# Performance work log

Hardware: AMD Instinct MI355X
Metric: run time of the kernel (lower is better)

## Reference

```python
"""Hybrid decoder layer with parallel head groups (Hymba-style integration).

One pre-RMSNorm, one combined input projection whose output columns are partitioned
between two token mixers that read the same normalised input:
  A: causal sliding-window grouped-query attention (window 128) with learned per-head
     attention sinks (gpt-oss style), banded 128-query blocks.
  B: causal dilated sliding-window attention (LongNet mixture of dilations): every B head
     evaluates the (window, dilation) patterns (128,1), (512,4), (2048,16). Keys at
     distances 0, d, 2d, ..., window are gathered by stride (sequence regrouped into
     stride-d subsequences) and the three pattern outputs are combined with weights
     proportional to their softmax denominators.
Both mixers use QK-norm and partial rotary (first quarter of head dims, theta 5e5).
Head-group outputs are concatenated and mapped by one output projection, followed by a
pre-RMSNorm squared-ReLU MLP.

Inputs:  x (BATCH, SEQ, D_MODEL) float32, positions (BATCH, SEQ) int32, per-layer
         parameters stacked on a leading DEPTH axis.
Output:  (BATCH, SEQ, D_MODEL).
"""
import jax, jax.numpy as jnp
from jax import lax

D_MODEL = 1024
BATCH = 32
SEQ = 2048
DEPTH = 1

HEAD_DIM = 64
N_HEADS_A = 8
N_KV_HEADS_A = 2
GROUP_A = N_HEADS_A // N_KV_HEADS_A
N_HEADS_B = 8
WINDOW_A = 128
DILATED_PATTERNS = ((128, 1), (512, 4), (2048, 16))
ROPE_THETA = 500000.0
ROPE_DIM = HEAD_DIM // 4
D_FF = 4 * D_MODEL
BLOCK = 128
EPS = 1e-6

WIDTH_QA = N_HEADS_A * HEAD_DIM
WIDTH_KA = N_KV_HEADS_A * HEAD_DIM
WIDTH_B = N_HEADS_B * HEAD_DIM
MIX_WIDTH = WIDTH_QA + WIDTH_B
PROJ_WIDTH = WIDTH_QA + 2 * WIDTH_KA + 3 * WIDTH_B
SPLITS = (WIDTH_QA,
          WIDTH_QA + WIDTH_KA,
          WIDTH_QA + 2 * WIDTH_KA,
          WIDTH_QA + 2 * WIDTH_KA + WIDTH_B,
          WIDTH_QA + 2 * WIDTH_KA + 2 * WIDTH_B)


def rms_norm(t, gain):
    t32 = t.astype(jnp.float32)
    y = t32 * lax.rsqrt(jnp.mean(t32 * t32, axis=-1, keepdims=True) + EPS)
    return (y * gain.astype(jnp.float32)).astype(t.dtype)


def rope_tables(positions):
    inv_freq = ROPE_THETA ** (-(jnp.arange(0, ROPE_DIM, 2, dtype=jnp.float32) / ROPE_DIM))
    ang = positions.astype(jnp.float32)[..., None] * inv_freq
    return jnp.cos(ang)[:, :, None, :], jnp.sin(ang)[:, :, None, :]


def apply_partial_rope(t, cos, sin):
    rot = t[..., :ROPE_DIM].astype(jnp.float32)
    x1, x2 = rot[..., :ROPE_DIM // 2], rot[..., ROPE_DIM // 2:]
    r = jnp.concatenate([x1 * cos - x2 * sin, x2 * cos + x1 * sin], axis=-1)
    return jnp.concatenate([r.astype(t.dtype), t[..., ROPE_DIM:]], axis=-1)


def banded_attention(q, k, v, max_dist, sinks=None):
    """Causal banded attention: query t sees keys s with 0 <= t - s <= max_dist (<= BLOCK).
    q (N, L, Hkv, G, D); k, v (N, L, Hkv, D); sinks (Hkv, G) or None.
    Returns out (N, L, Hkv, G, D) and log-sum-exp of scores (N, L, Hkv, G) (sink excluded)."""
    n, L, hkv, g, dh = q.shape
    nb = -(-L // BLOCK)
    pad = nb * BLOCK - L
    q = jnp.pad(q, ((0, 0), (0, pad), (0, 0), (0, 0), (0, 0)))
    kv_pad = ((0, 0), (BLOCK, pad), (0, 0), (0, 0))
    kb = jnp.pad(k, kv_pad).reshape(n, nb + 1, BLOCK, hkv, dh)
    vb = jnp.pad(v, kv_pad).reshape(n, nb + 1, BLOCK, hkv, dh)
    kw = jnp.concatenate([kb[:, :-1], kb[:, 1:]], axis=2)
    vw = jnp.concatenate([vb[:, :-1], vb[:, 1:]], axis=2)
    qb = q.reshape(n, nb, BLOCK, hkv, g, dh)
    s = jnp.einsum('nbqhgd,nbkhd->nbhgqk', qb, kw,
                   preferred_element_type=jnp.float32) * (dh ** -0.5)
    qi = jnp.arange(BLOCK)[:, None]
    kj = jnp.arange(2 * BLOCK)[None, :]
    dist = BLOCK + qi - kj
    band = (dist >= 0) & (dist <= max_dist)
    blk = jnp.arange(nb)[:, None, None]
    mask = band[None] & ((blk > 0) | (kj[None] >= BLOCK))
    s = jnp.where(mask[:, None, None], s, -jnp.inf)
    m = jnp.max(s, axis=-1)
    if sinks is not None:
        sink = sinks.astype(jnp.float32)[:, :, None]
        m = jnp.maximum(m, sink)
    p = jnp.exp(s - m[..., None])
    den = jnp.sum(p, axis=-1)
    lse = m + jnp.log(den)
    if sinks is not None:
        den = den + jnp.exp(sink - m)
    p = p / den[..., None]
    o = jnp.einsum('nbhgqk,nbkhd->nbqhgd', p.astype(v.dtype), vw)
    o = o.reshape(n, nb * BLOCK, hkv, g, dh)[:, :L]
    lse = jnp.transpose(lse, (0, 1, 4, 2, 3)).reshape(n, nb * BLOCK, hkv, g)[:, :L]
    return o, lse


def dilated_attention(q, k, v):
    """Causal LongNet-style mixture of dilated sliding windows. q, k, v (B, S, H, D)."""
    b, s, h, dh = q.shape
    outs, lses = [], []
    for window, dil in DILATED_PATTERNS:
        sub = s // dil
        def to_sub(t):
            return t.reshape(b, sub, dil, h, dh).transpose(0, 2, 1, 3, 4).reshape(b * dil, sub, h, dh)
        o, lse = banded_attention(to_sub(q)[:, :, :, None], to_sub(k), to_sub(v), window // dil)
        outs.append(o[:, :, :, 0].reshape(b, dil, sub, h, dh).transpose(0, 2, 1, 3, 4).reshape(b, s, h, dh))
        lses.append(lse[..., 0].reshape(b, dil, sub, h).transpose(0, 2, 1, 3).reshape(b, s, h))
    wts = jax.nn.softmax(jnp.stack(lses, axis=0), axis=0)
    out = sum(wts[i][..., None] * outs[i].astype(jnp.float32) for i in range(len(outs)))
    return out.astype(q.dtype)


def setup_inputs(seed: int = 0) -> dict:
    key = jax.random.key(seed)
    ks = jax.random.split(key, 14)
    f32 = jnp.float32
    x = jax.random.normal(ks[0], (BATCH, SEQ, D_MODEL), f32)
    offsets = jax.random.randint(ks[1], (BATCH, 1), 0, 4096, dtype=jnp.int32)
    positions = offsets + jnp.arange(SEQ, dtype=jnp.int32)[None, :]
    gain = lambda k, n: 1.0 + 0.1 * jax.random.normal(k, (DEPTH, n), f32)
    return {
        "x": x,
        "positions": positions,
        "attn_norm_gain": gain(ks[2], D_MODEL),
        "w_in": jax.random.normal(ks[3], (DEPTH, D_MODEL, PROJ_WIDTH), f32) * D_MODEL ** -0.5,
        "q_norm_a": gain(ks[4], HEAD_DIM),
        "k_norm_a": gain(ks[5], HEAD_DIM),
        "sinks_a": 0.5 * jax.random.normal(ks[6], (DEPTH, N_HEADS_A), f32),
        "q_norm_b": gain(ks[7], HEAD_DIM),
        "k_norm_b": gain(ks[8], HEAD_DIM),
        "w_out": jax.random.normal(ks[9], (DEPTH, MIX_WIDTH, D_MODEL), f32) * MIX_WIDTH ** -0.5,
        "mlp_norm_gain": gain(ks[10], D_MODEL),
        "w_up": jax.random.normal(ks[11], (DEPTH, D_MODEL, D_FF), f32) * D_MODEL ** -0.5,
        "w_down": jax.random.normal(ks[12], (DEPTH, D_FF, D_MODEL), f32) * D_FF ** -0.5,
    }


def reference(x, positions, attn_norm_gain, w_in, q_norm_a, k_norm_a, sinks_a,
              q_norm_b, k_norm_b, w_out, mlp_norm_gain, w_up, w_down):
    b, s, _ = x.shape
    cos, sin = rope_tables(positions)
    h = x
    for layer in range(DEPTH):
        hn = rms_norm(h, attn_norm_gain[layer])
        proj = hn @ w_in[layer]
        qa, ka, va, qb, kb, vb = jnp.split(proj, SPLITS, axis=-1)
        qa = qa.reshape(b, s, N_HEADS_A, HEAD_DIM)
        ka = ka.reshape(b, s, N_KV_HEADS_A, HEAD_DIM)
        va = va.reshape(b, s, N_KV_HEADS_A, HEAD_DIM)
        qb = qb.reshape(b, s, N_HEADS_B, HEAD_DIM)
        kb = kb.reshape(b, s, N_HEADS_B, HEAD_DIM)
        vb = vb.reshape(b, s, N_HEADS_B, HEAD_DIM)
        qa = apply_partial_rope(rms_norm(qa, q_norm_a[layer]), cos, sin)
        ka = apply_partial_rope(rms_norm(ka, k_norm_a[layer]), cos, sin)
        qb = apply_partial_rope(rms_norm(qb, q_norm_b[layer]), cos, sin)
        kb = apply_partial_rope(rms_norm(kb, k_norm_b[layer]), cos, sin)
        oa, _ = banded_attention(qa.reshape(b, s, N_KV_HEADS_A, GROUP_A, HEAD_DIM), ka, va,
                                 WINDOW_A - 1, sinks_a[layer].reshape(N_KV_HEADS_A, GROUP_A))
        ob = dilated_attention(qb, kb, vb)
        mix = jnp.concatenate([oa.reshape(b, s, WIDTH_QA), ob.reshape(b, s, WIDTH_B)], axis=-1)
        h = h + mix @ w_out[layer]
        hn = rms_norm(h, mlp_norm_gain[layer])
        h = h + jnp.square(jax.nn.relu(hn @ w_up[layer])) @ w_down[layer]
    return h
```

## Files before the change

kernel.hip:

```cpp
#include <hip/hip_runtime.h>
#include <cstdio>
#include <cstdint>

#ifndef MK_N_LAUNCHES
#define MK_N_LAUNCHES 1
#endif
#ifndef REPEAT_MASK
#define REPEAT_MASK 0
#endif
#ifndef PROBE_MODE
#define PROBE_MODE 0
#endif
#define REP(k) for (int rep_ = 0; rep_ < 1 + ((REPEAT_MASK >> (k)) & 1); ++rep_)

namespace pg8 {
#define PG8_LAS __attribute__((address_space(3)))
typedef unsigned short bf16_t;
typedef short bf16x8 __attribute__((ext_vector_type(8)));
typedef float f32x4 __attribute__((ext_vector_type(4)));
typedef unsigned u32x4 __attribute__((ext_vector_type(4)));
constexpr int BM = 256, BK = 64, HALF = 128, HTB = HALF * BK * 2  , STAGE_BYTES = 8 * HTB, NXCD = 8, WGM = 8;

__host__ __device__ __forceinline__ int lds_byte(int r, int c) { const int st = (r >> 4) * 2 + (c >> 5), rr = r & 15, cc = c & 31, ob = rr * 64 + cc * 2; return st * 1024 + (ob ^ (((ob >> 9) & 1) << 5)); }
__host__ __device__ __forceinline__ void stage_rc(int b, int& R, int& C) { const int st = b / 1024, sb = b % 1024, swz = sb ^ (((sb >> 9) & 1) << 5); R = (st >> 1) * 16 + swz / 64; C = (st & 1) * 32 + (swz % 64) / 2; }
// ... 264 lines not shown
typedef unsigned short bf16;
typedef unsigned v4u __attribute__((ext_vector_type(4)));
typedef float f32x4 __attribute__((ext_vector_type(4)));
typedef GAS unsigned gu32;
#define RLX_AGENT __ATOMIC_RELAXED, __HIP_MEMORY_SCOPE_AGENT
#define LDS_WAIT() asm volatile("s_waitcnt lgkmcnt(0)" ::: "memory")
#define VM_WAIT() asm volatile("s_waitcnt vmcnt(0)" ::: "memory")
__device__ __forceinline__ unsigned f2bf(float f) { unsigned u = __builtin_bit_cast(unsigned, f); return (u + 0x7fffu + ((u >> 16) & 1u)) >> 16; }
__device__ __forceinline__ unsigned pk2(float lo, float hi) { return f2bf(lo) | (f2bf(hi) << 16); }
__device__ __forceinline__ float bf_lo(unsigned u) { return __uint_as_float(u << 16); }
__device__ __forceinline__ float bf_hi(unsigned u) { return __uint_as_float(u & 0xffff0000u); }

#define XB_TMO      128
#define XB_XCNT(j)  (256  + 64 * (j))
#define XB_XSUB(j)  (1280 + 64 * (j))
#define XB_XGEN(j)  (2304 + 64 * (j))
#define XB_TOP      3328
#define XB_TOPGEN   3392
#define XCD_BAR_WORDS 3456
#define XB_SPIN_CAP (1u << 18)

__device__ __forceinline__ unsigned xb_ld(unsigned* p)              { return __hip_atomic_load(p, __ATOMIC_RELAXED, __HIP_MEMORY_SCOPE_AGENT); }
__device__ __forceinline__ unsigned xb_add(unsigned* p, unsigned v) { return __hip_atomic_fetch_add(p, v, __ATOMIC_RELAXED, __HIP_MEMORY_SCOPE_AGENT); }
__device__ __forceinline__ unsigned xb_xcc_id() { return (unsigned)__builtin_amdgcn_s_getreg((3 << 11) | 20) & 0xFu; }
#define XB_SPIN(cond, bar) do { unsigned _sp = 0; while (cond) { __builtin_amdgcn_s_sleep(1); \
    if ((++_sp & 255u) == 0u) { if (xb_ld(&(bar)[XB_TMO])) break; if (_sp > XB_SPIN_CAP) { atomicAdd(&(bar)[XB_TMO], 1u); break; } } } } while (0)

struct XcdBarrier { unsigned* bar; unsigned x; volatile LAS unsigned* st; };

__device__ __forceinline__ XcdBarrier xcd_barrier_post(unsigned* bar, volatile LAS unsigned* st) {
    XcdBarrier b; b.bar = bar; b.x = xb_xcc_id(); b.st = st;
    if (threadIdx.x == 0) (void)xb_add(&bar[XB_XCNT(b.x)], 1u);
    return b;
}
__device__ __forceinline__ void xcd_barrier_complete(unsigned* bar, unsigned x, unsigned& nloc, unsigned& nx) {
    const unsigned G = gridDim.x * gridDim.y * gridDim.z;
    unsigned sum, cnt, mine, sp = 0u;
    for (;;) {
        sum = 0u; cnt = 0u; mine = 0u;
#pragma unroll
        for (unsigned j = 0; j < 16; ++j) { const unsigned c = xb_ld(&bar[XB_XCNT(j)]); sum += c; cnt += (c > 0u) ? 1u : 0u; mine = (j == x) ? c : mine; }
        if (sum == G) break;
        __builtin_amdgcn_s_sleep(1);
        if ((++sp & 255u) == 0u) { if (xb_ld(&bar[XB_TMO])) break; if (sp > XB_SPIN_CAP) { atomicAdd(&bar[XB_TMO], 1u); break; } }
    }
    nloc = mine > 0u ? mine : 1u; nx = cnt > 0u ? cnt : 1u;
}
__device__ __forceinline__ void xcd_barrier(const XcdBarrier& b) {
    asm volatile("s_waitcnt vmcnt(0)" ::: "memory");
    __syncthreads();
    if (threadIdx.x == 0) {
        unsigned* bar = b.bar;
        __builtin_amdgcn_s_waitcnt(0);
        unsigned nloc = b.st[0], nx = b.st[1];
        if (nloc == 0u) { xcd_barrier_complete(bar, b.x, nloc, nx); b.st[0] = nloc; b.st[1] = nx; }
        const unsigned old = xb_add(&bar[XB_XSUB(b.x)], 1u);
        const unsigned gen = old / nloc;
        if (old + 1u == (gen + 1u) * nloc) {
            __builtin_amdgcn_fence(__ATOMIC_RELEASE, "agent");
            asm volatile("s_waitcnt vmcnt(0)" ::: "memory");
            const unsigned og = xb_add(&bar[XB_TOP], 1u);
            const unsigned tg = og / nx;
            if (og + 1u == (tg + 1u) * nx) xb_add(&bar[XB_TOPGEN], 1u);
            else XB_SPIN(xb_ld(&bar[XB_TOPGEN]) == tg, bar);
            __builtin_amdgcn_fence(__ATOMIC_ACQUIRE, "agent");
            xb_add(&bar[XB_XGEN(b.x)], 1u);
            asm volatile("s_waitcnt vmcnt(0)" ::: "memory");
        } else {
            XB_SPIN(xb_ld(&bar[XB_XGEN(b.x)]) == gen, bar);
            __builtin_amdgcn_fence(__ATOMIC_ACQUIRE, "agent");
            asm volatile("s_waitcnt vmcnt(0)" ::: "memory");
        }
    }
    __syncthreads();
}

__device__ __forceinline__ float wave_sum(float v) {
#pragma unroll
    for (int o = 1; o < 64; o <<= 1) v += __shfl_xor(v, o);
    return v;
}
__device__ __forceinline__ float wave_max(float v) {
#pragma unroll
    for (int o = 1; o < 64; o <<= 1) v = __builtin_fmaxf(v, __shfl_xor(v, o));
    return v;
}
__device__ __forceinline__ void p0_transpose_item(const float* W, int K, int N, bf16* WT, const float* gk, LAS float* scr, int item, int lane) {
    const int nblk = N / 32, kb = item / nblk, nb = item % nblk, k0 = 64 * kb, n0 = 32 * nb;
    float wv[32];
#pragma unroll
    for (int i = 0; i < 32; ++i) wv[i] = W[(size_t)(k0 + 2 * i + (lane >> 5)) * N + n0 + (lane & 31)];
    if (gk) {
#pragma unroll
        for (int i = 0; i < 32; ++i) wv[i] *= gk[k0 + 2 * i + (lane >> 5)]; }
#pragma unroll
    for (int i = 0; i < 32; ++i) scr[(2 * i + (lane >> 5)) * 33 + (lane & 31)] = wv[i];
    LDS_WAIT(); asm volatile("" ::: "memory");
    const int c = lane & 7;
#pragma unroll
    for (int j = 0; j < 4; ++j) { const int n = (lane >> 3) + 8 * j; const LAS float* s = scr + (8 * c) * 33 + n;
        v4u o; o.x = pk2(s[0 * 33], s[1 * 33]); o.y = pk2(s[2 * 33], s[3 * 33]); o.z = pk2(s[4 * 33], s[5 * 33]); o.w = pk2(s[6 * 33], s[7 * 33]);
        *(GAS v4u*)(WT + (size_t)(n0 + n) * K + k0 + 8 * c) = o; }
    LDS_WAIT(); asm volatile("" ::: "memory");
}
template <int NR>
__device__ __forceinline__ void rms_rows_to_bf16(const float* xrow, const float* gain, bf16* orow, int lane) {
    f32x4 v[NR][4]; float s[NR];
#pragma unroll
    for (int r = 0; r < NR; ++r) { const GAS f32x4* xr = (const GAS f32x4*)(xrow + (size_t)r * D) + lane;
#pragma unroll
        for (int j = 0; j < 4; ++j) v[r][j] = __builtin_nontemporal_load(xr + 64 * j); }
    const GAS f32x4* gr = (const GAS f32x4*)gain + lane;
    f32x4 gg[4];
#pragma unroll
    for (int j = 0; j < 4; ++j) gg[j] = gr[64 * j];
#pragma unroll
    for (int r = 0; r < NR; ++r) { s[r] = 0.f;
#pragma unroll
        for (int j = 0; j < 4; ++j) s[r] += (v[r][j].x * v[r][j].x + v[r][j].y * v[r][j].y) + (v[r][j].z * v[r][j].z + v[r][j].w * v[r][j].w); }
#pragma unroll
    for (int o = 1; o < 64; o <<= 1) {
#pragma unroll
        for (int r = 0; r < NR; ++r) s[r] += __shfl_xor(s[r], o); }
#pragma unroll
    for (int r = 0; r < NR; ++r) { const float rstd = __builtin_amdgcn_rsqf(s[r] * (1.f / D) + RMS_EPS);
        GAS unsigned long long* o8 = (GAS unsigned long long*)(orow + (size_t)r * D) + lane;
#pragma unroll
        for (int j = 0; j < 4; ++j) { const f32x4 y = v[r][j] * rstd * gg[j];
            o8[64 * j] = (unsigned long long)pk2(y.x, y.y) | ((unsigned long long)pk2(y.z, y.w) << 32); } }
}

__device__ __forceinline__ void attn_naive(const bf16* PROJ, bf16* MIX, const float* gqa, const float* gka, const float* gqb, const float* gkb, const float* sinks, int gtid, int nthr) {
    float mqa = 0.f, mka = 0.f, mqb = 0.f, mkb = 0.f;
    for (int d = 0; d < HD; ++d) { mqa = __builtin_fmaxf(mqa, __builtin_fabsf(gqa[d])); mka = __builtin_fmaxf(mka, __builtin_fabsf(gka[d])); mqb = __builtin_fmaxf(mqb, __builtin_fabsf(gqb[d])); mkb = __builtin_fmaxf(mkb, __builtin_fabsf(gkb[d])); }
    const float shiftA = pg8::C2 * 64.f * mqa * mka, shiftB = pg8::C2 * 64.f * mqb * mkb;
    for (long item = gtid; item < (long)M * 16; item += nthr) {
        const int hh = (int)(item / M), m = (int)(item % M), t = m & (SEQ - 1), rowbase = m - t;
        const bool isA = hh < 8; const int h = hh & 7;
        const int qcol = isA ? COL_QA + h * 64 : COL_QB + h * 64, kcol = isA ? COL_KA + (h >> 2) * 64 : COL_KB + h * 64, vcol = isA ? COL_VA + (h >> 2) * 64 : COL_VB + h * 64;
        const float shift = isA ? shiftA : shiftB;
        float q[64], o[64]; float l = 0.f;
        { const v4u* qp = (const v4u*)(PROJ + (size_t)m * NPROJ + qcol);
#pragma unroll
          for (int c = 0; c < 8; ++c) { const v4u u = qp[c]; q[8 * c + 0] = bf_lo(u.x); q[8 * c + 1] = bf_hi(u.x); q[8 * c + 2] = bf_lo(u.y); q[8 * c + 3] = bf_hi(u.y); q[8 * c + 4] = bf_lo(u.z); q[8 * c + 5] = bf_hi(u.z); q[8 * c + 6] = bf_lo(u.w); q[8 * c + 7] = bf_hi(u.w); } }
#pragma unroll
        for (int d = 0; d < 64; ++d) o[d] = 0.f;
#define KEY(srow, wgt) do { const v4u* kp = (const v4u*)(PROJ + (size_t)(rowbase + (srow)) * NPROJ + kcol); float sc = 0.f; \
        _Pragma("unroll") for (int c = 0; c < 8; ++c) { const v4u u = kp[c]; sc += q[8 * c + 0] * bf_lo(u.x) + q[8 * c + 1] * bf_hi(u.x) + q[8 * c + 2] * bf_lo(u.y) + q[8 * c + 3] * bf_hi(u.y) + q[8 * c + 4] * bf_lo(u.z) + q[8 * c + 5] * bf_hi(u.z) + q[8 * c + 6] * bf_lo(u.w) + q[8 * c + 7] * bf_hi(u.w); } \
        const float p = (wgt) * __builtin_amdgcn_exp2f(sc - shift); l += p; const v4u* vp = (const v4u*)(PROJ + (size_t)(rowbase + (srow)) * NPROJ + vcol); \
        _Pragma("unroll") for (int c = 0; c < 8; ++c) { const v4u u = vp[c]; o[8 * c + 0] += p * bf_lo(u.x); o[8 * c + 1] += p * bf_hi(u.x); o[8 * c + 2] += p * bf_lo(u.y); o[8 * c + 3] += p * bf_hi(u.y); o[8 * c + 4] += p * bf_lo(u.z); o[8 * c + 5] += p * bf_hi(u.z); o[8 * c + 6] += p * bf_lo(u.w); o[8 * c + 7] += p * bf_hi(u.w); } } while (0)
        if (isA) {
            for (int dist = 0; dist <= 127 && dist <= t; ++dist) KEY(t - dist, 1.0f);
            l += __builtin_amdgcn_exp2f(sinks[h] * 1.4426950408889634f - shift);
        } else {
            for (int dist = 0; dist <= 128 && dist <= t; ++dist) { const float w = 1.0f + (((dist & 3) == 0) ? 1.0f : 0.0f) + (((dist & 15) == 0) ? 1.0f : 0.0f); KEY(t - dist, w); }
            for (int dist = 132; dist <= 512 && dist <= t; dist += 4) { const float w = 1.0f + (((dist & 15) == 0) ? 1.0f : 0.0f); KEY(t - dist, w); }
            for (int dist = 528; dist <= t; dist += 16) KEY(t - dist, 1.0f);
        }
#undef KEY
        const float rl = 1.0f / l;
        v4u* op = (v4u*)(MIX + (size_t)m * D + hh * 64);
#pragma unroll
        for (int c = 0; c < 8; ++c) { v4u u; u.x = pk2(o[8 * c + 0] * rl, o[8 * c + 1] * rl); u.y = pk2(o[8 * c + 2] * rl, o[8 * c + 3] * rl); u.z = pk2(o[8 * c + 4] * rl, o[8 * c + 5] * rl); u.w = pk2(o[8 * c + 6] * rl, o[8 * c + 7] * rl); op[c] = u; }
    }
}


typedef short a_bf16x8 __attribute__((ext_vector_type(8)));
typedef short a_s16x4 __attribute__((ext_vector_type(4)));
typedef float a_f32x16 __attribute__((ext_vector_type(16)));
typedef float a_f32x2 __attribute__((ext_vector_type(2)));
typedef __bf16 a_bf16x2 __attribute__((ext_vector_type(2)));
__device__ __forceinline__ unsigned a_cvtpk(float lo, float hi) { a_f32x2 v = {lo, hi}; a_bf16x2 b = __builtin_convertvector(v, a_bf16x2); return __builtin_bit_cast(unsigned, b); }
__device__ __forceinline__ a_s16x4 a_vtr(LAS const unsigned char* p) { return __builtin_bit_cast(a_s16x4, __builtin_amdgcn_ds_read_tr16_b64_v4i16((LAS a_s16x4*)p)); }
constexpr int ATT_WLDS = 16384;
constexpr int ATT_STG = 8192, ATT_STG_PITCH = 144;

struct AttnTask { int qrow0, qrs, qcol, kcol, vcol, n1, row1, D01, kt2lo, kt2hi, row2, D02, qstep2, maxd2, orow0, ors, ocol; float shift, sinkterm; };

__device__ __forceinline__ void attn_task(const bf16* __restrict__ PROJ, bf16* __restrict__ MIX, LAS unsigned char* wl, const int lane, const AttnTask& T) {
    const int i = lane & 31, hh = lane >> 5;
    a_bf16x8 qf[4];
    { const bf16* qp = PROJ + (size_t)(T.qrow0 + i * T.qrs) * NPROJ + T.qcol + 8 * hh;
#pragma unroll
      for (int s = 0; s < 4; ++s) qf[s] = *(const a_bf16x8*)(qp + 16 * s); }
    a_f32x16 o0 = {}, o1 = {}; float lsum = 0.f;
    const int Dl1 = T.D01 + i - 4 * hh, Dl2 = T.D02 + T.qstep2 * i - 4 * hh;
    float wg[4];
#pragma unroll
    for (int c = 0; c < 4; ++c) wg[c] = ((Dl1 & 3) == c) ? 1.0f : 0.0f;
    const int nt = T.n1 + (T.kt2hi - T.kt2lo);
    const int klane = i * NPROJ + 8 * hh, vlane = (lane >> 3) * NPROJ + (lane & 7) * 8;
    LAS unsigned char* vw = wl + ((lane & 7) >> 2) * 2048 + (lane >> 3) * 64 + (lane & 3) * 16;
    LAS const unsigned char* tra = wl + (4 * hh + ((lane & 15) >> 2)) * 64 + ((lane >> 4) & 1) * 32 + (lane & 3) * 8;
    a_f32x16 negs;
#pragma unroll
    for (int r = 0; r < 16; ++r) negs[r] = -T.shift;
    v4u kn[4]; v4u vn[4];
#define ATT_LOAD(j) do { const int seg1_ = (j) < T.n1; const int kt_ = seg1_ ? (j) : T.kt2lo + ((j) - T.n1); const int row_ = seg1_ ? T.row1 + 128 * kt_ : T.row2 + 32 * kt_; const int rs_ = seg1_ ? 4 : 1; \
        const bf16* kb_ = PROJ + (size_t)row_ * NPROJ + T.kcol + (size_t)(vlane - (lane & 7) * 8) * rs_ + (lane & 7) * 8; const bf16* vb_ = PROJ + (size_t)row_ * NPROJ + T.vcol + (size_t)(vlane - (lane & 7) * 8) * rs_ + (lane & 7) * 8; \
        _Pragma("unroll") for (int jj = 0; jj < 4; ++jj) kn[jj] = *(const v4u*)(kb_ + (size_t)(8 * jj * rs_) * NPROJ); \
        _Pragma("unroll") for (int jj = 0; jj < 4; ++jj) vn[jj] = *(const v4u*)(vb_ + (size_t)(8 * jj * rs_) * NPROJ); } while (0)
    ATT_LOAD(0);
    for (int j = 0; j < nt; ++j) {
        v4u kr[4]; v4u vr[4];
#pragma unroll
        for (int s = 0; s < 4; ++s) { kr[s] = kn[s]; vr[s] = vn[s]; }
        if (j + 1 < nt) ATT_LOAD(j + 1);
        const bool seg1 = j < T.n1; const int kt = seg1 ? j : T.kt2lo + (j - T.n1);
        const int Dt = (seg1 ? Dl1 : Dl2) - 32 * kt;
        const int D0 = (seg1 ? T.D01 : T.D02) - 32 * kt, qst = seg1 ? 1 : T.qstep2, maxd = seg1 ? 128 : T.maxd2;
        const int dpmin = D0 - 31, dpmax = D0 + 31 * qst;
        const int cls = (dpmin >= 0 && dpmax <= maxd) ? 1 : (dpmin > maxd ? 2 : 0);
#pragma unroll
        for (int jj = 0; jj < 4; ++jj) *(LAS v4u*)(vw + 512 * jj) = vr[jj];
#pragma unroll
        for (int jj = 0; jj < 4; ++jj) *(LAS v4u*)(wl + 4096 + (lane & 7) * 512 + (((8 * jj + (lane >> 3)) ^ (lane & 7)) * 16)) = kr[jj];
        a_bf16x8 kf[4];
#pragma unroll
        for (int s = 0; s < 4; ++s) kf[s] = *(LAS const a_bf16x8*)(wl + 4096 + (2 * s + hh) * 512 + ((i ^ (2 * s + hh)) * 16));
        a_f32x16 S = negs;
#pragma unroll
        for (int s = 0; s < 4; ++s) S = __builtin_amdgcn_mfma_f32_32x32x16_bf16(kf[s], qf[s], S, 0, 0, 0);
        float p[16];
        float wm[4];
#pragma unroll
        for (int c = 0; c < 4; ++c) wm[c] = seg1 ? wg[c] : 0.0f;
        if (cls == 1) {
#pragma unroll
            for (int r = 0; r < 16; ++r) p[r] = (1.0f + wm[r & 3]) * __builtin_amdgcn_exp2f(S[r]);
        } else if (cls == 2) {
#pragma unroll
            for (int r = 0; r < 16; ++r) p[r] = wm[r & 3] * __builtin_amdgcn_exp2f(S[r]);
        } else {
#pragma unroll
            for (int r = 0; r < 16; ++r) { const int dp = Dt - ((r & 3) + 8 * (r >> 2));
                const float w = (((unsigned)dp <= (unsigned)maxd) ? 1.0f : 0.0f) + ((dp >= 0) ? wm[r & 3] : 0.0f);
                p[r] = w * __builtin_amdgcn_exp2f(S[r]); }
        }
        float ls = 0.f;
#pragma unroll
        for (int r = 0; r < 16; ++r) ls += p[r];
        lsum += ls;
        a_bf16x8 pb0, pb1;
        { v4u w0, w1; w0.x = a_cvtpk(p[0], p[1]); w0.y = a_cvtpk(p[2], p[3]); w0.z = a_cvtpk(p[4], p[5]); w0.w = a_cvtpk(p[6], p[7]);
          w1.x = a_cvtpk(p[8], p[9]); w1.y = a_cvtpk(p[10], p[11]); w1.z = a_cvtpk(p[12], p[13]); w1.w = a_cvtpk(p[14], p[15]);
          pb0 = __builtin_bit_cast(a_bf16x8, w0); pb1 = __builtin_bit_cast(a_bf16x8, w1); }
        {
            a_s16x4 lo, hi;
#define ATT_VF (a_bf16x8){lo[0], lo[1], lo[2], lo[3], hi[0], hi[1], hi[2], hi[3]}
            lo = a_vtr(tra);               hi = a_vtr(tra + 512);               o0 = __builtin_amdgcn_mfma_f32_32x32x16_bf16(ATT_VF, pb0, o0, 0, 0, 0);
            lo = a_vtr(tra + 1024);        hi = a_vtr(tra + 1024 + 512);        o0 = __builtin_amdgcn_mfma_f32_32x32x16_bf16(ATT_VF, pb1, o0, 0, 0, 0);
            lo = a_vtr(tra + 2048);        hi = a_vtr(tra + 2048 + 512);        o1 = __builtin_amdgcn_mfma_f32_32x32x16_bf16(ATT_VF, pb0, o1, 0, 0, 0);
            lo = a_vtr(tra + 2048 + 1024); hi = a_vtr(tra + 2048 + 1024 + 512); o1 = __builtin_amdgcn_mfma_f32_32x32x16_bf16(ATT_VF, pb1, o1, 0, 0, 0);
#undef ATT_VF
        }
    }
#undef ATT_LOAD
    const float ltot = lsum + __shfl_xor(lsum, 32) + T.sinkterm;
    const float rl = 1.0f / ltot;
    LAS unsigned char* stg = wl + ATT_STG;
#pragma unroll
    for (int g = 0; g < 4; ++g) {
        typedef unsigned u32x2_t __attribute__((ext_vector_type(2)));
        u32x2_t a, b2;
        a.x = a_cvtpk(o0[4 * g] * rl, o0[4 * g + 1] * rl); a.y = a_cvtpk(o0[4 * g + 2] * rl, o0[4 * g + 3] * rl);
        b2.x = a_cvtpk(o1[4 * g] * rl, o1[4 * g + 1] * rl); b2.y = a_cvtpk(o1[4 * g + 2] * rl, o1[4 * g + 3] * rl);
        *(LAS u32x2_t*)(stg + i * ATT_STG_PITCH + (8 * g + 4 * hh) * 2) = a;
        *(LAS u32x2_t*)(stg + i * ATT_STG_PITCH + (32 + 8 * g + 4 * hh) * 2) = b2;
    }
#pragma unroll
    for (int jj = 0; jj < 4; ++jj) { const int row = jj * 8 + (lane >> 3), ch = lane & 7;
        const v4u v = *(LAS const v4u*)(stg + row * ATT_STG_PITCH + ch * 16);
        *(v4u*)(MIX + (size_t)(T.orow0 + row * T.ors) * D + T.ocol + ch * 8) = v; }
}

__device__ __forceinline__ void attn_phase(const bf16* PROJ, bf16* MIX, const float* gqa, const float* gka, const float* gqb, const float* gkb, const float* sinks, LAS unsigned char* lds, int vcu, int G, int wave, int lane) {
    const float mqa = wave_max(__builtin_fabsf(gqa[lane])), mka = wave_max(__builtin_fabsf(gka[lane])), mqb = wave_max(__builtin_fabsf(gqb[lane])), mkb = wave_max(__builtin_fabsf(gkb[lane]));
    const float shiftA = pg8::C2 * 64.f * mqa * mka, shiftB = pg8::C2 * 64.f * mqb * mkb;
    LAS unsigned char* wl = lds + wave * ATT_WLDS;
    for (int v = vcu; v < BATCH * 8; v += G) {
        const int b = v >> 3, h = v & 7, rowb = b * SEQ;
        for (int k = 0; k < 16; ++k) {
            AttnTask T;
            if (k < 8) {
                const int r = wave & 3, half = wave >> 2, pr = 2 * (k >> 1) + half, c = (k & 1) ? 15 - pr : pr;
                T.qrow0 = rowb + 128 * c + r; T.qrs = 4; T.qcol = COL_QB + h * 64; T.kcol = COL_KB + h * 64; T.vcol = COL_VB + h * 64;
                T.n1 = c + 1; T.row1 = rowb + r; T.D01 = 32 * c;
                T.kt2lo = (c == 0) ? 4 : 0; T.kt2hi = 8; T.row2 = rowb + 128 * c - 128; T.D02 = 128 + r; T.qstep2 = 4; T.maxd2 = 128;
                T.orow0 = T.qrow0; T.ors = 4; T.ocol = 512 + h * 64; T.shift = shiftB; T.sinkterm = 0.f;
            } else {
                const int c = wave + 8 * (k - 8);
                T.qrow0 = rowb + 32 * c; T.qrs = 1; T.qcol = COL_QA + h * 64; T.kcol = COL_KA + (h >> 2) * 64; T.vcol = COL_VA + (h >> 2) * 64;
                T.n1 = 0; T.row1 = rowb; T.D01 = 0;
                T.kt2lo = (c < 4) ? 4 - c : 0; T.kt2hi = 5; T.row2 = rowb + 32 * c - 128; T.D02 = 128; T.qstep2 = 1; T.maxd2 = 127;
                T.orow0 = T.qrow0; T.ors = 1; T.ocol = h * 64; T.shift = shiftA; T.sinkterm = __builtin_amdgcn_exp2f(sinks[h] * 1.4426950408889634f - shiftA);
            }
            attn_task(PROJ, MIX, wl, lane, T);
        }
    }
}


constexpr int A2_SLOT = 32768, A2_STG = 98304, A2_STG_W = 4608, A2_NROUNDS = 72 + 23;
struct RIter { int ph, p, k; };
__device__ __forceinline__ void ri_next(RIter& it) { it.k++; const int n = (it.ph == 0) ? 2 * it.p + 2 : ((it.p == 0) ? 2 : 3); if (it.k == n) { it.k = 0; it.p++; if (it.p == 8) { it.p = 0; it.ph++; } } }
__device__ __forceinline__ int ri_blk(const RIter& it) { return (it.ph == 0) ? it.k : ((it.p == 0) ? it.k : 2 * it.p - 1 + it.k); }

__device__ __forceinline__ void attn_phase2(const bf16* __restrict__ PROJ, bf16* __restrict__ MIX, const float* sinks,
                                            LAS unsigned char* lds, int vcu, int G, int wave, int lane, const int mode) {
    const int i = lane & 31, hh = lane >> 5, r = wave & 3, grp = wave >> 2;
    const float NINF = -__builtin_inff();
    unsigned offK[2], offV[2];
#pragma unroll
    for (int j = 0; j < 2; ++j) { const int n = 2 * wave + j, slot = 8 * n + (lane >> 3), cp = lane & 7;
        const int rk = slot ^ ((slot >> 4) & 3), ch = cp ^ ((slot >> 1) & 7); offK[j] = (unsigned)(rk * NPROJ + ch * 8);
        const int rv = slot ^ ((slot >> 2) & 3), dh = (cp >> 2) ^ ((slot >> 1) & 1); offV[j] = (unsigned)(rv * NPROJ + dh * 32 + (cp & 3) * 8); }
    int k1[4], ke[4], ko[4], v1[2], v2[4];
    { const int rho = 4 * i + r, slot = rho ^ ((rho >> 4) & 3), sw = (slot >> 1) & 7;
#pragma unroll
      for (int s = 0; s < 4; ++s) k1[s] = slot * 128 + (((2 * s + hh) ^ sw) * 16); }
    { const int xe = i ^ (i >> 4), xo = i ^ (2 | (i >> 4));
#pragma unroll
      for (int s = 0; s < 4; ++s) { ke[s] = xe * 128 + (((2 * s + hh) ^ ((xe >> 1) & 7)) * 16); ko[s] = xo * 128 + (((2 * s + hh) ^ ((xo >> 1) & 7)) * 16); } }
    { const int q4 = (lane & 15) >> 2, g = (lane >> 4) & 1, pp = lane & 3;
#pragma unroll
      for (int dh = 0; dh < 2; ++dh) { const int sl = 16 * hh + 4 * q4 + (r ^ q4); v1[dh] = 16384 + sl * 128 + ((dh ^ ((sl >> 1) & 1)) * 64) + g * 32 + pp * 8; }
#pragma unroll
      for (int x = 0; x < 4; ++x) { const int dh = x >> 1, e = x & 1, kk = 8 * e + 4 * hh + q4, sl = kk ^ ((kk >> 2) & 3); v2[x] = 16384 + sl * 128 + ((dh ^ ((sl >> 1) & 1)) * 64) + g * 32 + pp * 8; } }
    a_f32x16 c1F, c1R;
#pragma unroll
    for (int q = 0; q < 16; ++q) { const bool mt = ((q & 3) == (i & 3)); c1F[q] = mt ? 1.0f : 0.0f; c1R[q] = mt ? 0.0f : NINF; }
    LAS unsigned char* stg = lds + A2_STG + wave * A2_STG_W;
#define A2_WAIT_V(n) asm volatile("s_waitcnt vmcnt(" #n ")" ::: "memory")
#define A2_OFFQ(q) (((q) & 3) + 8 * ((q) >> 2))
#define A2_CHAIN(S, C, KA) do { a_bf16x8 kf0_ = *(LAS const a_bf16x8*)(lds + (KA)[0]), kf1_ = *(LAS const a_bf16x8*)(lds + (KA)[1]), kf2_ = *(LAS const a_bf16x8*)(lds + (KA)[2]), kf3_ = *(LAS const a_bf16x8*)(lds + (KA)[3]); \
        S = __builtin_amdgcn_mfma_f32_32x32x16_bf16(kf0_, qf[0], C, 0, 0, 0); S = __builtin_amdgcn_mfma_f32_32x32x16_bf16(kf1_, qf[1], S, 0, 0, 0); \
        S = __builtin_amdgcn_mfma_f32_32x32x16_bf16(kf2_, qf[2], S, 0, 0, 0); S = __builtin_amdgcn_mfma_f32_32x32x16_bf16(kf3_, qf[3], S, 0, 0, 0); } while (0)
#define A2_TAIL(S, VA) do { float p_[16]; _Pragma("unroll") for (int q = 0; q < 16; ++q) p_[q] = __builtin_amdgcn_exp2f(S[q]); \
        lsum += ((p_[0] + p_[1]) + (p_[2] + p_[3])) + ((p_[4] + p_[5]) + (p_[6] + p_[7])) + (((p_[8] + p_[9]) + (p_[10] + p_[11])) + ((p_[12] + p_[13]) + (p_[14] + p_[15]))); \
        a_bf16x8 pb0_, pb1_; { v4u w0_, w1_; w0_.x = a_cvtpk(p_[0], p_[1]); w0_.y = a_cvtpk(p_[2], p_[3]); w0_.z = a_cvtpk(p_[4], p_[5]); w0_.w = a_cvtpk(p_[6], p_[7]); \
          w1_.x = a_cvtpk(p_[8], p_[9]); w1_.y = a_cvtpk(p_[10], p_[11]); w1_.z = a_cvtpk(p_[12], p_[13]); w1_.w = a_cvtpk(p_[14], p_[15]); \
          pb0_ = __builtin_bit_cast(a_bf16x8, w0_); pb1_ = __builtin_bit_cast(a_bf16x8, w1_); } \
        a_s16x4 lo_, hi_; \
        lo_ = a_vtr(lds + VA(0, 0, 0)); hi_ = a_vtr(lds + VA(0, 0, 1)); o0 = __builtin_amdgcn_mfma_f32_32x32x16_bf16((a_bf16x8){lo_[0], lo_[1], lo_[2], lo_[3], hi_[0], hi_[1], hi_[2], hi_[3]}, pb0_, o0, 0, 0, 0); \
        lo_ = a_vtr(lds + VA(0, 1, 0)); hi_ = a_vtr(lds + VA(0, 1, 1)); o0 = __builtin_amdgcn_mfma_f32_32x32x16_bf16((a_bf16x8){lo_[0], lo_[1], lo_[2], lo_[3], hi_[0], hi_[1], hi_[2], hi_[3]}, pb1_, o0, 0, 0, 0); \
        lo_ = a_vtr(lds + VA(1, 0, 0)); hi_ = a_vtr(lds + VA(1, 0, 1)); o1 = __builtin_amdgcn_mfma_f32_32x32x16_bf16((a_bf16x8){lo_[0], lo_[1], lo_[2], lo_[3], hi_[0], hi_[1], hi_[2], hi_[3]}, pb0_, o1, 0, 0, 0); \
        lo_ = a_vtr(lds + VA(1, 1, 0)); hi_ = a_vtr(lds + VA(1, 1, 1)); o1 = __builtin_amdgcn_mfma_f32_32x32x16_bf16((a_bf16x8){lo_[0], lo_[1], lo_[2], lo_[3], hi_[0], hi_[1], hi_[2], hi_[3]}, pb1_, o1, 0, 0, 0); } while (0)
    for (int v = vcu; v < BATCH * 8; v += G) {
        const int b = v >> 3, h = v & 7, rowb = b * SEQ;
        const float sinkterm = __builtin_amdgcn_exp2f(sinks[h] * 1.4426950408889634f);
#define A2_ISSUE(it, sl) do { const int blk_ = ri_blk(it); const bf16* kb_ = PROJ + (size_t)(rowb + 128 * blk_) * NPROJ + ((it).ph == 0 ? COL_KB + h * 64 : COL_KA + (h >> 2) * 64); \
        const bf16* vb_ = PROJ + (size_t)(rowb + 128 * blk_) * NPROJ + ((it).ph == 0 ? COL_VB + h * 64 : COL_VA + (h >> 2) * 64); \
        _Pragma("unroll") for (int j_ = 0; j_ < 2; ++j_) { \
            __builtin_amdgcn_global_load_lds((const unsigned*)(kb_ + offK[j_]), (LAS unsigned*)(lds + (sl) * A2_SLOT + (2 * wave + j_) * 1024), 16, 0, 0); \
            __builtin_amdgcn_global_load_lds((const unsigned*)(vb_ + offV[j_]), (LAS unsigned*)(lds + (sl) * A2_SLOT + 16384 + (2 * wave + j_) * 1024), 16, 0, 0); } } while (0)
        RIter cons = {0, 0, 0}, iss = {0, 0, 0};
        if (mode != 2) A2_ISSUE(iss, 0); ri_next(iss); if (mode != 2) A2_ISSUE(iss, 1); ri_next(iss);
        int slot = 0, islot = 2;
        a_bf16x8 qf[4]; a_f32x16 o0 = {}, o1 = {}; float lsum = 0.f;
#pragma unroll
        for (int s = 0; s < 4; ++s) qf[s] = (a_bf16x8){0, 0, 0, 0, 0, 0, 0, 0};
        for (int round = 0; round < A2_NROUNDS; ++round) {
            if (round + 1 < A2_NROUNDS) A2_WAIT_V(4); else A2_WAIT_V(0);
            __builtin_amdgcn_s_barrier(); asm volatile("" ::: "memory");
            if (iss.ph < 2) { if (mode != 2) A2_ISSUE(iss, islot); ri_next(iss); }
            islot = (islot == 2) ? 0 : islot + 1;
            const bool isB = cons.ph == 0;
            const int cw = isB ? 2 * cons.p + grp : 8 * cons.p + wave;
            const int blk = ri_blk(cons);
            const int nr = isB ? 2 * cons.p + 2 : ((cons.p == 0) ? 2 : 3);
            const bool first = cons.k == 0, last = isB ? (blk == cw) : (cons.k == nr - 1);
            const int qrow0 = isB ? rowb + 128 * cw + r : rowb + 32 * cw, qrs = isB ? 4 : 1;
            if (first && mode != 1) {
                const bf16* qp = PROJ + (size_t)(qrow0 + i * qrs) * NPROJ + (isB ? COL_QB : COL_QA) + h * 64 + 8 * hh;
#pragma unroll
                for (int s = 0; s < 4; ++s) qf[s] = *(const a_bf16x8*)(qp + 16 * s);
#pragma unroll
                for (int s = 0; s < 4; ++s) asm volatile("" : "+v"(qf[s]));
                o0 = (a_f32x16){}; o1 = (a_f32x16){}; lsum = 0.f;
            }
            const int sbo = slot * A2_SLOT;
            if (mode != 1) {
            if (isB && blk <= cw) {
                const int d = cw - blk;
                int ka[4];
#pragma unroll
                for (int s = 0; s < 4; ++s) ka[s] = k1[s] + sbo;
                a_f32x16 S;
                if (d >= 5) { A2_CHAIN(S, c1R, ka); }
                else if (d >= 1 && d <= 3) { A2_CHAIN(S, c1F, ka); }
                else { const int Dt = 32 * d + i - 4 * hh; a_f32x16 C;
                    if (d == 0) {
#pragma unroll
                        for (int q = 0; q < 16; ++q) C[q] = (A2_OFFQ(q) <= Dt) ? c1F[q] : NINF;
                    } else {
#pragma unroll
                        for (int q = 0; q < 16; ++q) C[q] = (A2_OFFQ(q) >= Dt - 128) ? c1F[q] : c1R[q];
                    }
                    A2_CHAIN(S, C, ka); }
                const int vb0 = v1[0] + sbo, vb1 = v1[1] + sbo;
#define A2_VA1(dh, sp, e) (((dh) ? vb1 : vb0) + (sp) * 8192 + (e) * 4096)
                A2_TAIL(S, A2_VA1);
#undef A2_VA1
            }
            int t2lo, t2hi, lo0, maxd;
            if (isB) { t2lo = 0; t2hi = (blk == cw || blk == cw - 1) ? 4 : 0; maxd = 128; lo0 = r - ((blk == cw) ? 128 : 0) + 4 * i - 4 * hh; }
            else { const int t0 = 4 * blk; t2lo = (cw - 4 - t0) > 0 ? (cw - 4 - t0) : 0; t2hi = (cw - t0 + 1) < 4 ? (cw - t0 + 1) : 4; maxd = 127; lo0 = 32 * (cw - t0) + i - 4 * hh - 127; }
#define A2_MASKC(C, LO) do { _Pragma("unroll") for (int q = 0; q < 16; ++q) C[q] = ((unsigned)(A2_OFFQ(q) - (LO)) <= (unsigned)maxd) ? 0.0f : NINF; } while (0)
            int t2 = t2lo;
            for (; t2 + 1 < t2hi; t2 += 2) {
                const int tba = sbo + t2 * 4096, tbb = tba + 4096;
                int kaa[4], kab[4];
#pragma unroll
                for (int s = 0; s < 4; ++s) { kaa[s] = ((t2 & 1) ? ko[s] : ke[s]) + tba; kab[s] = ((t2 & 1) ? ke[s] : ko[s]) + tbb; }
                a_f32x16 Ca, Cb, Sa, Sb;
                A2_MASKC(Ca, lo0 - 32 * t2); A2_MASKC(Cb, lo0 - 32 * t2 - 32);
                { a_bf16x8 fa0 = *(LAS const a_bf16x8*)(lds + kaa[0]), fb0 = *(LAS const a_bf16x8*)(lds + kab[0]), fa1 = *(LAS const a_bf16x8*)(lds + kaa[1]), fb1 = *(LAS const a_bf16x8*)(lds + kab[1]);
                  a_bf16x8 fa2 = *(LAS const a_bf16x8*)(lds + kaa[2]), fb2 = *(LAS const a_bf16x8*)(lds + kab[2]), fa3 = *(LAS const a_bf16x8*)(lds + kaa[3]), fb3 = *(LAS const a_bf16x8*)(lds + kab[3]);
                  Sa = __builtin_amdgcn_mfma_f32_32x32x16_bf16(fa0, qf[0], Ca, 0, 0, 0); Sb = __builtin_amdgcn_mfma_f32_32x32x16_bf16(fb0, qf[0], Cb, 0, 0, 0);
                  Sa = __builtin_amdgcn_mfma_f32_32x32x16_bf16(fa1, qf[1], Sa, 0, 0, 0); Sb = __builtin_amdgcn_mfma_f32_32x32x16_bf16(fb1, qf[1], Sb, 0, 0, 0);
                  Sa = __builtin_amdgcn_mfma_f32_32x32x16_bf16(fa2, qf[2], Sa, 0, 0, 0); Sb = __builtin_amdgcn_mfma_f32_32x32x16_bf16(fb2, qf[2], Sb, 0, 0, 0);
                  Sa = __builtin_amdgcn_mfma_f32_32x32x16_bf16(fa3, qf[3], Sa, 0, 0, 0); Sb = __builtin_amdgcn_mfma_f32_32x32x16_bf16(fb3, qf[3], Sb, 0, 0, 0); }
                const int vx0 = v2[0] + tba, vx1 = v2[1] + tba, vx2 = v2[2] + tba, vx3 = v2[3] + tba;
#define A2_VA2(dh, sp, e) (((dh) ? ((e) ? vx3 : vx2) : ((e) ? vx1 : vx0)) + (sp) * 2048)
#define A2_VA2B(dh, sp, e) (((dh) ? ((e) ? vx3 : vx2) : ((e) ? vx1 : vx0)) + (sp) * 2048 + 4096)
                A2_TAIL(Sa, A2_VA2);
                A2_TAIL(Sb, A2_VA2B);
#undef A2_VA2B
#undef A2_VA2
            }
            if (t2 < t2hi) {
                const int tbo = sbo + t2 * 4096;
                int ka[4];
#pragma unroll
                for (int s = 0; s < 4; ++s) ka[s] = ((t2 & 1) ? ko[s] : ke[s]) + tbo;
                a_f32x16 C, S;
                A2_MASKC(C, lo0 - 32 * t2);
                A2_CHAIN(S, C, ka);
                const int vx0 = v2[0] + tbo, vx1 = v2[1] + tbo, vx2 = v2[2] + tbo, vx3 = v2[3] + tbo;
#define A2_VA2(dh, sp, e) (((dh) ? ((e) ? vx3 : vx2) : ((e) ? vx1 : vx0)) + (sp) * 2048)
                A2_TAIL(S, A2_VA2);
#undef A2_VA2
            }
#undef A2_MASKC
            }
            if (last && mode != 1) {
                const float ltot = lsum + __shfl_xor(lsum, 32) + (isB ? 0.f : sinkterm);
                const float rl = 1.0f / ltot;
#pragma unroll
                for (int g = 0; g < 4; ++g) {
                    typedef unsigned u32x2_t __attribute__((ext_vector_type(2)));
                    u32x2_t a, b2;
                    a.x = a_cvtpk(o0[4 * g] * rl, o0[4 * g + 1] * rl); a.y = a_cvtpk(o0[4 * g + 2] * rl, o0[4 * g + 3] * rl);
                    b2.x = a_cvtpk(o1[4 * g] * rl, o1[4 * g + 1] * rl); b2.y = a_cvtpk(o1[4 * g + 2] * rl, o1[4 * g + 3] * rl);
                    *(LAS u32x2_t*)(stg + i * ATT_STG_PITCH + (8 * g + 4 * hh) * 2) = a;
                    *(LAS u32x2_t*)(stg + i * ATT_STG_PITCH + (32 + 8 * g + 4 * hh) * 2) = b2;
                }
                const int ocol = isB ? 512 + h * 64 : h * 64;
#pragma unroll
                for (int jj = 0; jj < 4; ++jj) { const int row = jj * 8 + (lane >> 3), ch = lane & 7;
                    const v4u vv = *(LAS const v4u*)(stg + row * ATT_STG_PITCH + ch * 16);
                    if (mode == 0) *(v4u*)(MIX + (size_t)(qrow0 + row * qrs) * D + ocol + ch * 8) = vv; else asm volatile("" :: "v"(vv)); }
            }
            slot = (slot == 2) ? 0 : slot + 1; ri_next(cons);
        }
        A2_WAIT_V(0); __builtin_amdgcn_s_barrier(); asm volatile("" ::: "memory");
#undef A2_ISSUE
    }
#undef A2_WAIT_V
#undef A2_OFFQ
#undef A2_CHAIN
#undef A2_TAIL
}

struct Args { const float* in[13]; float* out; unsigned char* ws; int ph_lo, ph_hi, li, pad; };
__global__ void __launch_bounds__(NWAVES * 64, 2) hymba_fwd(Args args) {
    extern __shared__ __attribute__((aligned(16))) unsigned char lds[];
    LAS unsigned char* L = (LAS unsigned char*)lds;
    volatile LAS unsigned* MISC = (volatile LAS unsigned*)(L + MISC_OFF);
    const int tid = threadIdx.x, lane = tid & 63, wave = __builtin_amdgcn_readfirstlane(tid >> 6);
    const int G = gridDim.x; const int bx = blockIdx.x; const int vcu = (G % 8 == 0) ? (bx % 8) * (G / 8) + bx / 8 : bx;
    unsigned char* ws = args.ws;
    gu32* ctl = (gu32*)(ws + WS_CTL);
    const float* x = args.in[0]; const int* positions = (const int*)args.in[1]; const float* g_attn = args.in[2]; const float* w_in = args.in[3];
    const float* gqa = args.in[4]; const float* gka = args.in[5]; const float* sinks = args.in[6]; const float* gqb = args.in[7]; const float* gkb = args.in[8];
    const float* w_out = args.in[9]; const float* g_mlp = args.in[10]; const float* w_up = args.in[11]; const float* w_dn = args.in[12];
    float* out = args.out;
    bf16* Win_t = (bf16*)(ws + WS_WIN); bf16* Wout_t = (bf16*)(ws + WS_WOUT); bf16* Wup_t = (bf16*)(ws + WS_WUP); bf16* Wdn_t = (bf16*)(ws + WS_WDN);
    float* rope = (float*)(ws + WS_ROPE); float* ssp = (float*)(ws + WS_SS);
    bf16* XN = (bf16*)(ws + WS_XN); bf16* PROJ = (bf16*)(ws + WS_PROJ); bf16* MIXB = (bf16*)(ws + WS_MIX); bf16* HID = (bf16*)(ws + WS_HID);
    for (int u = tid; u < (LDS_BYTES - LDSCTL_OFF) / 4; u += NWAVES * 64) ((LAS unsigned*)(L + LDSCTL_OFF))[u] = 0u;
    __syncthreads();
    const int bli = (N_LAUNCHES == PER_PHASE) ? 0 : args.li;
    XcdBarrier bar; bar.bar = (unsigned*)(ctl + CW_BAR) + bli * XCD_BAR_WORDS; bar.x = 0; bar.st = nullptr;
    if (N_LAUNCHES != PER_PHASE) bar = xcd_barrier_post((unsigned*)(ctl + CW_BAR) + bli * XCD_BAR_WORDS, MISC + 8);
#define GRID_BAR(seam) do { if (N_LAUNCHES == PER_PHASE) { if (tid == 0) __hip_atomic_store(ctl + CW_TMO, 0xBADBA0u | (unsigned)(seam), RLX_AGENT); } else { xcd_barrier(bar); } } while (0)
    const int lo = args.ph_lo, hi = args.ph_hi;
#define IN(k) (lo <= (k) && (k) < hi)
#define BOTH(k) (IN(k) && IN((k) + 1))

    if (IN(0)) { REP(0) {
        LAS float* scr = (LAS float*)(L + RING_OFF + wave * 16384);
        const int gw = vcu * NWAVES + wave, NGW = G * NWAVES;
        constexpr int I_IN = (D / 64) * (NPROJ / 32), I_OUT = (D / 64) * (D / 32), I_UP = (D / 64) * (FF / 32), I_DN = (FF / 64) * (D / 32);
        constexpr int NITEMS = I_IN + I_OUT + I_UP + I_DN;
        for (int it = gw; it < NITEMS; it += NGW) {
            int r = it;
            if (r < I_IN) { p0_transpose_item(w_in, D, NPROJ, Win_t, nullptr, scr, r, lane); continue; } r -= I_IN;
            if (r < I_OUT) { p0_transpose_item(w_out, D, D, Wout_t, nullptr, scr, r, lane); continue; } r -= I_OUT;
            if (r < I_UP) { p0_transpose_item(w_up, D, FF, Wup_t, g_mlp, scr, r, lane); continue; } r -= I_UP;
            p0_transpose_item(w_dn, FF, D, Wdn_t, nullptr, scr, r, lane);
        }
        for (int m = gw * 4; m < M; m += NGW * 4) rms_rows_to_bf16<4>(x + (size_t)m * D, g_attn, XN + (size_t)m * D, lane);
        for (int it = gw * 64 + lane; it < M * 8; it += NGW * 64) {
            const int m = it >> 3, i = it & 7;
            const float inv_freq = (i == 0) ? 1.0f : (i == 1) ? 0.193922743f : (i == 2) ? 0.0376060307f : (i == 3) ? 0.00729266461f : (i == 4) ? 0.00141421356f : (i == 5) ? 0.000274248188f : (i == 6) ? 5.3182961e-05f : 1.03133862e-05f;
            const float ang = (float)positions[m] * inv_freq;
            double rev = (double)ang * 0.15915494309189535; rev -= __builtin_floor(rev);
            const float rf = (float)rev;
            rope[(size_t)m * 16 + i] = __builtin_amdgcn_cosf(rf); rope[(size_t)m * 16 + 8 + i] = __builtin_amdgcn_sinf(rf);
        }
        }
        if (BOTH(0)) GRID_BAR(0);
    }
    if (IN(1)) {
        pg8::Gemm g{XN, Win_t, M, NPROJ, D}; pg8::StaticOrder S; S.init(M, NPROJ, G, (int)blockIdx.x);
        pg8::EpiQKV E{PROJ, NPROJ, gqa, gka, gqb, gkb, rope};
        REP(1) pg8::gemm_phase<pg8::EpiQKV, pg8::StaticOrder, true>(L + RING_OFF, g, S, E);
        if (BOTH(1)) GRID_BAR(1);
    }
    if (IN(2)) {
#if defined(NAIVE_ATTN)
        attn_naive(PROJ, MIXB, gqa, gka, gqb, gkb, sinks, vcu * (NWAVES * 64) + tid, G * NWAVES * 64);
#else
#if defined(ATTN_V1)
        REP(2) attn_phase(PROJ, MIXB, gqa, gka, gqb, gkb, sinks, L + RING_OFF, vcu, G, wave, lane);
#else
        REP(2) attn_phase2(PROJ, MIXB, sinks, L + RING_OFF, vcu, G, wave, lane, rep_ == 0 ? 0 : PROBE_MODE);
#endif
#endif
        if (BOTH(2)) GRID_BAR(2);
    }
    if (IN(3)) {
        pg8::Gemm g{MIXB, Wout_t, M, D, D}; pg8::StaticOrder S; S.init(M, D, G, (int)blockIdx.x);
        pg8::EpiOut E{x, XN, ssp, D};
        REP(3) pg8::gemm_phase<pg8::EpiOut, pg8::StaticOrder, true>(L + RING_OFF, g, S, E);
        if (BOTH(3)) GRID_BAR(3);
    }
    if (IN(4)) {
        pg8::Gemm g{XN, Wup_t, M, FF, D}; pg8::StaticOrder S; S.init(M, FF, G, (int)blockIdx.x);
        pg8::EpiUp E{ssp, HID, FF, 1.0f / D, RMS_EPS};
        REP(4) pg8::gemm_phase<pg8::EpiUp, pg8::StaticOrder, true>(L + RING_OFF, g, S, E);
        if (BOTH(4)) GRID_BAR(4);
    }
    if (IN(5)) {
        pg8::Gemm g{HID, Wdn_t, M, D, FF}; pg8::StaticOrder S; S.init(M, D, G, (int)blockIdx.x);
        pg8::EpiDown E{XN, out, D};
        pg8::gemm_phase<pg8::EpiDown, pg8::StaticOrder, true>(L + RING_OFF, g, S, E);
    }
#undef IN
#undef BOTH
}

extern "C" void kernel_launch(void* const* d_in, const int* in_sizes, int n_in, void* d_out, int out_size, void* d_ws, size_t ws_size, hipStream_t stream) {
    static int grid = 0;
    if (grid == 0) {
        if (n_in != 13 || in_sizes[0] != M * D || out_size != M * D || ws_size < WS_END) { fprintf(stderr, "kernel_launch: shape/workspace mismatch (n_in %d in0 %d out %d ws %zu); nothing launched\n", n_in, n_in > 0 ? in_sizes[0] : -1, out_size, ws_size); grid = -1; return; }
        int dev = 0, cus = 0, per_cu = 0;
        if (hipGetDevice(&dev) != hipSuccess || hipDeviceGetAttribute(&cus, hipDeviceAttributeMultiprocessorCount, dev) != hipSuccess) { fprintf(stderr, "kernel_launch: device query failed\n"); grid = -1; return; }
        if (hipFuncSetAttribute((const void*)hymba_fwd, hipFuncAttributeMaxDynamicSharedMemorySize, LDS_BYTES) != hipSuccess) { fprintf(stderr, "kernel_launch: hipFuncSetAttribute failed\n"); grid = -1; return; }
        if (hipOccupancyMaxActiveBlocksPerMultiprocessor(&per_cu, (const void*)hymba_fwd, NWAVES * 64, LDS_BYTES) != hipSuccess || per_cu < 1)
            fprintf(stderr, "kernel_launch: note: occupancy query reports %d workgroups per CU\n", per_cu);
        (void)hipGetLastError();
        grid = cus;
    }
    if (grid < 0) return;
    if (hipMemsetAsync((char*)d_ws + WS_CTL, 0, CTL_ZERO_BYTES, stream) != hipSuccess) { fprintf(stderr, "kernel_launch: hipMemsetAsync failed\n"); return; }
    Args a{};
    for (int i = 0; i < 13; ++i) a.in[i] = (const float*)d_in[i];
    a.out = (float*)d_out; a.ws = (unsigned char*)d_ws;
    static_assert(N_LAUNCHES == 1 || N_LAUNCHES == PER_PHASE, "MK_N_LAUNCHES must be 1 or 6");
    for (int li = 0; li < N_LAUNCHES; ++li) {
        a.ph_lo = (N_LAUNCHES == PER_PHASE) ? li : 0; a.ph_hi = (N_LAUNCHES == PER_PHASE) ? li + 1 : PER_PHASE; a.li = li;
        hipLaunchKernelGGL(hymba_fwd, dim3(grid), dim3(NWAVES * 64), LDS_BYTES, stream, a);
        const hipError_t le = hipPeekAtLastError();
        if (le != hipSuccess) { fprintf(stderr, "kernel_launch: launch %d failed: %s\n", li, hipGetErrorName(le)); break; }
    }
}
```

Measured before the change: 1.669 ms.

## Restructure phase-2 A-head schedule into linear block sweep and prefetch next Q

Replaces the per-chunk A-phase round iteration (2-3 K/V blocks per chunk) with a single sweep over 16 K/V blocks, where waves 0-3 and 4-7 take alternating query chunks so each loaded block serves two chunks. This cuts the number of rounds and redundant K/V loads. It also prefetches the next task's Q fragment into registers one round early, hiding global-load latency behind the current round's compute. The cost is more registers for the Q prefetch buffer and more complex live/first/last bookkeeping, with idle waves on some rounds.

```diff
diff --git a/kernel.hip b/kernel.hip
--- a/kernel.hip
+++ b/kernel.hip
@@ -590,10 +590,19 @@
 }
 
 
-constexpr int A2_SLOT = 32768, A2_STG = 98304, A2_STG_W = 4608, A2_NROUNDS = 72 + 23;
+constexpr int A2_SLOT = 32768, A2_STG = 98304, A2_STG_W = 4608, A2_NROUNDS = 72 + 16;
 struct RIter { int ph, p, k; };
-__device__ __forceinline__ void ri_next(RIter& it) { it.k++; const int n = (it.ph == 0) ? 2 * it.p + 2 : ((it.p == 0) ? 2 : 3); if (it.k == n) { it.k = 0; it.p++; if (it.p == 8) { it.p = 0; it.ph++; } } }
-__device__ __forceinline__ int ri_blk(const RIter& it) { return (it.ph == 0) ? it.k : ((it.p == 0) ? it.k : 2 * it.p - 1 + it.k); }
+__device__ __forceinline__ void ri_next(RIter& it) { it.k++; if (it.ph == 0) { if (it.k == 2 * it.p + 2) { it.k = 0; it.p++; if (it.p == 8) { it.p = 0; it.ph = 1; } } } else if (it.k == 16) { it.k = 0; it.ph++; } }
+__device__ __forceinline__ int ri_blk(const RIter& it) { return it.k; }
+struct WTask { int cw; bool isB, first, last, live; };
+__device__ __forceinline__ WTask wt_of(const RIter& it, int wave) {
+    WTask t; t.isB = it.ph == 0; const int blk = it.k;
+    if (t.isB) { t.cw = 2 * it.p + (wave >> 2); t.first = blk == 0; t.last = blk == t.cw; t.live = blk <= t.cw; }
+    else if (wave < 4) { t.cw = 8 * ((blk + 1) >> 1) + wave; t.first = (blk & 1) || blk == 0; t.last = !(blk & 1); t.live = t.cw < 64; }
+    else { t.cw = 8 * (blk >> 1) + wave; t.first = !(blk & 1); t.last = (blk & 1); t.live = true; }
+    if (it.ph >= 2) { t.live = false; t.first = false; t.last = false; }
+    return t;
+}
 
 __device__ __forceinline__ void attn_phase2(const bf16* __restrict__ PROJ, bf16* __restrict__ MIX, const float* sinks,
                                             LAS unsigned char* lds, int vcu, int G, int wave, int lane, const int mode) {
@@ -646,27 +655,32 @@
         RIter cons = {0, 0, 0}, iss = {0, 0, 0};
         if (mode != 2) A2_ISSUE(iss, 0); ri_next(iss); if (mode != 2) A2_ISSUE(iss, 1); ri_next(iss);
         int slot = 0, islot = 2;
-        a_bf16x8 qf[4]; a_f32x16 o0 = {}, o1 = {}; float lsum = 0.f;
-#pragma unroll
-        for (int s = 0; s < 4; ++s) qf[s] = (a_bf16x8){0, 0, 0, 0, 0, 0, 0, 0};
+        a_bf16x8 qf[4], qn[4]; a_f32x16 o0 = {}, o1 = {}; float lsum = 0.f;
+        { const WTask w0 = wt_of(cons, wave); const int nrow0 = rowb + 128 * w0.cw + r;
+          const bf16* qp = PROJ + (size_t)(nrow0 + i * 4) * NPROJ + COL_QB + h * 64 + 8 * hh;
+#pragma unroll
+          for (int s = 0; s < 4; ++s) { qn[s] = *(const a_bf16x8*)(qp + 16 * s); qf[s] = qn[s]; } }
         for (int round = 0; round < A2_NROUNDS; ++round) {
             if (round + 1 < A2_NROUNDS) A2_WAIT_V(4); else A2_WAIT_V(0);
             __builtin_amdgcn_s_barrier(); asm volatile("" ::: "memory");
             if (iss.ph < 2) { if (mode != 2) A2_ISSUE(iss, islot); ri_next(iss); }
             islot = (islot == 2) ? 0 : islot + 1;
-            const bool isB = cons.ph == 0;
-            const int cw = isB ? 2 * cons.p + grp : 8 * cons.p + wave;
-            const int blk = ri_blk(cons);
-            const int nr = isB ? 2 * cons.p + 2 : ((cons.p == 0) ? 2 : 3);
-            const bool first = cons.k == 0, last = isB ? (blk == cw) : (cons.k == nr - 1);
+            const WTask wt = wt_of(cons, wave);
+            const bool isB = wt.isB, first = wt.first && wt.live, last = wt.last && wt.live;
+            const int cw = wt.cw, blk = ri_blk(cons);
             const int qrow0 = isB ? rowb + 128 * cw + r : rowb + 32 * cw, qrs = isB ? 4 : 1;
             if (first && mode != 1) {
-                const bf16* qp = PROJ + (size_t)(qrow0 + i * qrs) * NPROJ + (isB ? COL_QB : COL_QA) + h * 64 + 8 * hh;
-#pragma unroll
-                for (int s = 0; s < 4; ++s) qf[s] = *(const a_bf16x8*)(qp + 16 * s);
-#pragma unroll
-                for (int s = 0; s < 4; ++s) asm volatile("" : "+v"(qf[s]));
+#pragma unroll
+                for (int s = 0; s < 4; ++s) qf[s] = qn[s];
                 o0 = (a_f32x16){}; o1 = (a_f32x16){}; lsum = 0.f;
+            }
+            RIter nxr = cons; ri_next(nxr); const WTask wn = wt_of(nxr, wave);
+            const bool prefetch_q = wn.first && wn.live && mode != 1;
+            if (prefetch_q) {
+                const int nrow0 = wn.isB ? rowb + 128 * wn.cw + r : rowb + 32 * wn.cw, nrs = wn.isB ? 4 : 1;
+                const bf16* qp = PROJ + (size_t)(nrow0 + i * nrs) * NPROJ + (wn.isB ? COL_QB : COL_QA) + h * 64 + 8 * hh;
+#pragma unroll
+                for (int s = 0; s < 4; ++s) qn[s] = *(const a_bf16x8*)(qp + 16 * s);
             }
             const int sbo = slot * A2_SLOT;
             if (mode != 1) {
@@ -694,7 +708,7 @@
             }
             int t2lo, t2hi, lo0, maxd;
             if (isB) { t2lo = 0; t2hi = (blk == cw || blk == cw - 1) ? 4 : 0; maxd = 128; lo0 = r - ((blk == cw) ? 128 : 0) + 4 * i - 4 * hh; }
-            else { const int t0 = 4 * blk; t2lo = (cw - 4 - t0) > 0 ? (cw - 4 - t0) : 0; t2hi = (cw - t0 + 1) < 4 ? (cw - t0 + 1) : 4; maxd = 127; lo0 = 32 * (cw - t0) + i - 4 * hh - 127; }
+            else { const int t0 = 4 * blk; t2lo = (cw - 4 - t0) > 0 ? (cw - 4 - t0) : 0; t2hi = (cw - t0 + 1) < 4 ? (cw - t0 + 1) : 4; maxd = 127; lo0 = 32 * (cw - t0) + i - 4 * hh - 127; if (!wt.live) t2hi = t2lo; }
 #define A2_MASKC(C, LO) do { _Pragma("unroll") for (int q = 0; q < 16; ++q) C[q] = ((unsigned)(A2_OFFQ(q) - (LO)) <= (unsigned)maxd) ? 0.0f : NINF; } while (0)
             int t2 = t2lo;
             for (; t2 + 1 < t2hi; t2 += 2) {
@@ -750,6 +764,10 @@
                 for (int jj = 0; jj < 4; ++jj) { const int row = jj * 8 + (lane >> 3), ch = lane & 7;
                     const v4u vv = *(LAS const v4u*)(stg + row * ATT_STG_PITCH + ch * 16);
                     if (mode == 0) *(v4u*)(MIX + (size_t)(qrow0 + row * qrs) * D + ocol + ch * 8) = vv; else asm volatile("" :: "v"(vv)); }
+            }
+            if (prefetch_q) {
+#pragma unroll
+                for (int s = 0; s < 4; ++s) asm volatile("" : "+v"(qn[s]));
             }
             slot = (slot == 2) ? 0 : slot + 1; ri_next(cons);
         }
```

Result: no change. 1.657 ms (-0.7%).
